# Kernel tuning notes

Measured on AMD Instinct MI355X. Metric: run time of the kernel, lower is better.

## Reference

```python
import math
import jax, jax.numpy as jnp
from jax import lax
import numpy as np

D_MODEL = 1024
BATCH = 8
SEQ = 2048
DEPTH = 2

MEM_LEN = 256
EPS = 1e-6

SB_HEADS = 8
SB_HD = 64
SB_W = SB_HEADS * SB_HD
SB_BLOCK = 128

DN_HEADS = 4
DN_HD = 128
DN_W = DN_HEADS * DN_HD
DN_CONV = 4
DN_CHUNK = 64

RET_HEADS = 4
RET_QK_HD = 64
RET_V_HD = 128
RET_QK_W = RET_HEADS * RET_QK_HD
RET_V_W = RET_HEADS * RET_V_HD
RET_CHUNK = 128
ROPE_BASE = 10000.0

MEM_HEADS = 4
MEM_HD = 64
MEM_W = MEM_HEADS * MEM_HD

N_BRANCH = 4

IN_SPLITS = (SB_W, SB_W, SB_W, SB_W,
             DN_W, DN_W, DN_W, DN_W, DN_HEADS, DN_HEADS,
             RET_QK_W, RET_QK_W, RET_V_W, RET_V_W,
             MEM_W,
             N_BRANCH * D_MODEL)
IN_COLS = sum(IN_SPLITS)


def rmsnorm(x, g):
    xf = x.astype(jnp.float32)
    y = xf * lax.rsqrt(jnp.mean(xf * xf, axis=-1, keepdims=True) + EPS) * g.astype(jnp.float32)
    return y.astype(x.dtype)


def l2norm(x):
    return x * lax.rsqrt(jnp.sum(x * x, axis=-1, keepdims=True) + EPS)


def split_heads(t, n_heads):
    b, s, _ = t.shape
    return t.reshape(b, s, n_heads, -1).transpose(0, 2, 1, 3)


def merge_heads(t):
    b, h, s, d = t.shape
    return t.transpose(0, 2, 1, 3).reshape(b, s, h * d)


def stick_breaking_attention(q, k, v):
    s_len = q.shape[2]
    scale = SB_HD ** -0.5
    qf, kf, vf = q.astype(jnp.float32), k.astype(jnp.float32), v.astype(jnp.float32)
    outs = []
    for i in range(s_len // SB_BLOCK):
        q0, q1 = i * SB_BLOCK, (i + 1) * SB_BLOCK
        z = jnp.einsum('bhqd,bhkd->bhqk', qf[:, :, q0:q1], kf[:, :, :q1]) * scale
        t_idx = q0 + jnp.arange(SB_BLOCK)[:, None]
        s_idx = jnp.arange(q1)[None, :]
        causal = s_idx < t_idx
        log_stay = jnp.where(causal, jax.nn.log_sigmoid(-z), 0.0)
        after = lax.cumsum(log_stay, axis=3, reverse=True) - log_stay
        w = jnp.where(causal, jnp.exp(jax.nn.log_sigmoid(z) + after), 0.0)
        outs.append(jnp.einsum('bhqk,bhkd->bhqd', w, vf[:, :, :q1]))
    return jnp.concatenate(outs, axis=2).astype(q.dtype)


def causal_depthwise_conv(x, w):
    c = x.shape[-1]
    return lax.conv_general_dilated(
        x, w[:, None, :].astype(x.dtype), window_strides=(1,), padding=[(DN_CONV - 1, 0)],
        dimension_numbers=('NWC', 'WIO', 'NWC'), feature_group_count=c)


def gated_delta_rule(q, k, v, g, beta):
    out_dtype = v.dtype
    q, k, v = q.astype(jnp.float32), k.astype(jnp.float32), v.astype(jnp.float32)
    b, h, s_len, dk = q.shape
    dv = v.shape[-1]
    c = DN_CHUNK
    n = s_len // c
    q = q * dk ** -0.5

    def chunk(t):
        return t.reshape(b, h, n, c, *t.shape[3:])

    q, k, v, g, beta = chunk(q), chunk(k), chunk(v), chunk(g), chunk(beta)
    gc = jnp.cumsum(g, axis=-1)
    tril = jnp.tril(jnp.ones((c, c), bool))
    strict = jnp.tril(jnp.ones((c, c), bool), -1)
    decay = jnp.exp(jnp.where(tril, gc[..., :, None] - gc[..., None, :], -jnp.inf))
    k_beta = k * beta[..., None]
    v_beta = v * beta[..., None]
    lower = jnp.where(strict, jnp.einsum('bhncd,bhnmd->bhncm', k_beta, k) * decay, 0.0)
    eye = jnp.eye(c, dtype=jnp.float32)
    t_inv = lax.linalg.triangular_solve(eye + lower, jnp.broadcast_to(eye, lower.shape),
                                        left_side=True, lower=True, unit_diagonal=True)
    u = jnp.einsum('bhncm,bhnme->bhnce', t_inv, v_beta)
    w = jnp.einsum('bhncm,bhnmd->bhncd', t_inv, k_beta * jnp.exp(gc)[..., None])
    a_intra = jnp.where(tril, jnp.einsum('bhncd,bhnmd->bhncm', q, k) * decay, 0.0)

    def step(state, xs):
        q_c, k_c, u_c, w_c, a_c, g_c = xs
        v_new = u_c - jnp.einsum('bhcd,bhde->bhce', w_c, state)
        o = jnp.einsum('bhcd,bhde->bhce', q_c * jnp.exp(g_c)[..., None], state) \
            + jnp.einsum('bhcm,bhme->bhce', a_c, v_new)
        g_last = g_c[..., -1]
        state = state * jnp.exp(g_last)[..., None, None] + jnp.einsum(
            'bhcd,bhce->bhde', k_c * jnp.exp(g_last[..., None] - g_c)[..., None], v_new)
        return state, o

    xs = tuple(jnp.moveaxis(t, 2, 0) for t in (q, k, u, w, a_intra, gc))
    _, o = lax.scan(step, jnp.zeros((b, h, dk, dv), jnp.float32), xs)
    o = jnp.moveaxis(o, 0, 2).reshape(b, h, s_len, dv)
    return o.astype(out_dtype)


def rope(x, positions):
    half = x.shape[-1] // 2
    inv = ROPE_BASE ** (-jnp.arange(half, dtype=jnp.float32) / half)
    ang = positions[:, None, :, None].astype(jnp.float32) * inv
    cos, sin = jnp.cos(ang), jnp.sin(ang)
    xf = x.astype(jnp.float32)
    x1, x2 = xf[..., :half], xf[..., half:]
    return jnp.concatenate([x1 * cos - x2 * sin, x1 * sin + x2 * cos], axis=-1).astype(x.dtype)


def retention_chunkwise(q, k, v):
    out_dtype = v.dtype
    q, k, v = q.astype(jnp.float32), k.astype(jnp.float32), v.astype(jnp.float32)
    b, h, s_len, dk = q.shape
    dv = v.shape[-1]
    c = RET_CHUNK
    n = s_len // c
    k = k * dk ** -0.5
    log_gamma = jnp.log1p(-(2.0 ** (-5.0 - jnp.arange(h, dtype=jnp.float32))))
    idx = jnp.arange(c, dtype=jnp.float32)
    rel = idx[:, None] - idx[None, :]
    intra_decay = jnp.where(rel >= 0, jnp.exp(jnp.maximum(rel, 0.0) * log_gamma[:, None, None]), 0.0)
    cross_decay = jnp.exp((idx + 1.0) * log_gamma[:, None])
    state_decay = jnp.exp((c - 1.0 - idx) * log_gamma[:, None])
    chunk_decay = jnp.exp(c * log_gamma)

    def chunk(t):
        return jnp.moveaxis(t.reshape(b, h, n, c, t.shape[-1]), 2, 0)

    qc, kc, vc = chunk(q), chunk(k), chunk(v)
    scores = jnp.einsum('nbhcd,nbhmd->nbhcm', qc, kc) * intra_decay[None, None]
    o_intra = jnp.einsum('nbhcm,nbhme->nbhce', scores, vc)

    def step(state, xs):
        q_c, k_c, v_c = xs
        o_cross = jnp.einsum('bhcd,bhde->bhce', q_c, state) * cross_decay[None, :, :, None]
        state = state * chunk_decay[None, :, None, None] + jnp.einsum(
            'bhcd,bhce->bhde', k_c * state_decay[None, :, :, None], v_c)
        return state, o_cross

    _, o_cross = lax.scan(step, jnp.zeros((b, h, dk, dv), jnp.float32), (qc, kc, vc))
    o = jnp.moveaxis(o_intra + o_cross, 0, 2).reshape(b, h, s_len, dv)
    return o.astype(out_dtype)


def head_groupnorm(o, g):
    of = o.astype(jnp.float32)
    mu = jnp.mean(of, axis=-1, keepdims=True)
    var = jnp.mean(jnp.square(of - mu), axis=-1, keepdims=True)
    y = (of - mu) * lax.rsqrt(var + EPS) * g[None, :, None, :].astype(jnp.float32)
    return y.astype(o.dtype)


def memory_cross_attention(q, mem, mem_g, w_kv):
    mem_n = rmsnorm(mem, mem_g)
    kv = jnp.einsum('bmd,de->bme', mem_n, w_kv)
    km, vm = jnp.split(kv, 2, axis=-1)
    qh, kh, vh = split_heads(q, MEM_HEADS), split_heads(km, MEM_HEADS), split_heads(vm, MEM_HEADS)
    scores = jnp.einsum('bhsd,bhmd->bhsm', qh.astype(jnp.float32), kh.astype(jnp.float32)) * MEM_HD ** -0.5
    p = jax.nn.softmax(scores, axis=-1).astype(vh.dtype)
    return merge_heads(jnp.einsum('bhsm,bhmd->bhsd', p, vh))


def setup_inputs(seed: int = 0) -> dict:
    key = jax.random.key(seed)
    ks = jax.random.split(key, 24)
    f32 = jnp.float32

    def nrm(k, shape, scale):
        return jax.random.normal(k, shape, f32) * scale

    x = nrm(ks[0], (BATCH, SEQ, D_MODEL), 1.0)
    mem = nrm(ks[1], (BATCH, MEM_LEN, D_MODEL), 1.0)
    offset = jax.random.randint(ks[2], (BATCH, 1), 0, 4096, dtype=jnp.int32)
    positions = (offset + jnp.arange(SEQ, dtype=jnp.int32)[None, :]).astype(jnp.int32)

    norm_g = 1.0 + nrm(ks[3], (DEPTH, D_MODEL), 0.02)
    mem_norm_g = 1.0 + nrm(ks[4], (DEPTH, D_MODEL), 0.02)
    w_in = nrm(ks[5], (DEPTH, D_MODEL, IN_COLS), D_MODEL ** -0.5)
    b_gate = nrm(ks[6], (DEPTH, N_BRANCH * D_MODEL), 0.1)
    dn_conv_w = nrm(ks[7], (DEPTH, DN_CONV, 3 * DN_W), DN_CONV ** -0.5)
    dn_a_log = jnp.log(jax.random.uniform(ks[8], (DEPTH, DN_HEADS), f32, 1.0, 16.0))
    dt = jnp.exp(jax.random.uniform(ks[9], (DEPTH, DN_HEADS), f32, math.log(1e-3), math.log(1e-1)))
    dn_dt_bias = dt + jnp.log(-jnp.expm1(-dt))
    dn_norm_g = 1.0 + nrm(ks[10], (DEPTH, DN_HD), 0.02)
    ret_norm_g = 1.0 + nrm(ks[11], (DEPTH, RET_V_W), 0.02)
    w_mem_kv = nrm(ks[12], (DEPTH, D_MODEL, 2 * MEM_W), D_MODEL ** -0.5)
    w_br_sb = nrm(ks[13], (DEPTH, SB_W, D_MODEL), SB_W ** -0.5)
    w_br_dn = nrm(ks[14], (DEPTH, DN_W, D_MODEL), DN_W ** -0.5)
    w_br_ret = nrm(ks[15], (DEPTH, RET_V_W, D_MODEL), RET_V_W ** -0.5)
    w_br_mem = nrm(ks[16], (DEPTH, MEM_W, D_MODEL), MEM_W ** -0.5)
    w_out = nrm(ks[17], (DEPTH, D_MODEL, D_MODEL), D_MODEL ** -0.5)
    final_norm_g = 1.0 + nrm(ks[18], (D_MODEL,), 0.02)
    return {"x": x, "mem": mem, "positions": positions, "norm_g": norm_g,
            "mem_norm_g": mem_norm_g, "w_in": w_in, "b_gate": b_gate, "dn_conv_w": dn_conv_w,
            "dn_a_log": dn_a_log, "dn_dt_bias": dn_dt_bias, "dn_norm_g": dn_norm_g,
            "ret_norm_g": ret_norm_g, "w_mem_kv": w_mem_kv, "w_br_sb": w_br_sb,
            "w_br_dn": w_br_dn, "w_br_ret": w_br_ret, "w_br_mem": w_br_mem,
            "w_out": w_out, "final_norm_g": final_norm_g}


def reference(x, mem, positions, norm_g, mem_norm_g, w_in, b_gate, dn_conv_w, dn_a_log,
              dn_dt_bias, dn_norm_g, ret_norm_g, w_mem_kv, w_br_sb, w_br_dn, w_br_ret,
              w_br_mem, w_out, final_norm_g):
    b, s_len, _ = x.shape
    split_idx = np.cumsum(IN_SPLITS)[:-1].tolist()
    for l in range(DEPTH):
        h = rmsnorm(x, norm_g[l])
        proj = jnp.einsum('bsd,de->bse', h, w_in[l])
        (sb_q, sb_k, sb_v, sb_z,
         dn_q, dn_k, dn_v, dn_z, dn_a, dn_b,
         rt_q, rt_k, rt_v, rt_z,
         mem_q, gate_logits) = jnp.split(proj, split_idx, axis=-1)

        o_sb = stick_breaking_attention(split_heads(sb_q, SB_HEADS), split_heads(sb_k, SB_HEADS),
                                        split_heads(sb_v, SB_HEADS))
        o_sb = merge_heads(o_sb) * jax.nn.silu(sb_z)

        qkv = jax.nn.silu(causal_depthwise_conv(jnp.concatenate([dn_q, dn_k, dn_v], axis=-1), dn_conv_w[l]))
        cq, ck, cv = jnp.split(qkv, 3, axis=-1)
        cq = l2norm(split_heads(cq, DN_HEADS).astype(jnp.float32))
        ck = l2norm(split_heads(ck, DN_HEADS).astype(jnp.float32))
        cv = split_heads(cv, DN_HEADS)
        g_log = -jnp.exp(dn_a_log[l].astype(jnp.float32)) * jax.nn.softplus(
            dn_a.astype(jnp.float32) + dn_dt_bias[l].astype(jnp.float32))
        beta = jax.nn.sigmoid(dn_b.astype(jnp.float32))
        o_dn = gated_delta_rule(cq, ck, cv, g_log.transpose(0, 2, 1), beta.transpose(0, 2, 1))
        o_dn = merge_heads(rmsnorm(o_dn, dn_norm_g[l])) * jax.nn.silu(dn_z)

        rq = rope(split_heads(rt_q, RET_HEADS), positions)
        rk = rope(split_heads(rt_k, RET_HEADS), positions)
        o_rt = retention_chunkwise(rq, rk, split_heads(rt_v, RET_HEADS))
# ... rest of the reference not shown
```

## Files before the change

kernel.hip:

```cpp
#include <hip/hip_runtime.h>
#include <cstdio>
#include <cstdint>
#include <cmath>

#define LAS __attribute__((address_space(3)))
#define GAS __attribute__((address_space(1)))
#define DI __device__ __forceinline__
typedef unsigned short bf16_t;
typedef short bf16x8 __attribute__((ext_vector_type(8)));
typedef float f32x4 __attribute__((ext_vector_type(4)));
typedef unsigned u32x4 __attribute__((ext_vector_type(4)));
typedef unsigned u32x2 __attribute__((ext_vector_type(2)));

#ifndef MK_N_LAUNCHES
#define MK_N_LAUNCHES 1
#endif

constexpr int BATCH = 8, SEQ = 2048, D = 1024, T = BATCH * SEQ, DEPTH = 2, MEMLEN = 256;
constexpr int IN_COLS = 9992;
constexpr float EPS = 1e-6f;
constexpr int NPHASE = 14;

constexpr size_t MiB = 1u << 20;
constexpr size_t WS_CTL = 0, CTL_ZERO_BYTES = 1 * MiB;
// ... 9 lines not shown
constexpr size_t WS_VTSB = WS_R + 64 * MiB, WS_VTRT = WS_R + 80 * MiB;
constexpr size_t WS_SCR = WS_R + 64 * MiB;
constexpr size_t WS_DNI = 223 * MiB;
constexpr size_t WS_KVM = 295 * MiB;
constexpr size_t WS_ROPE = 299 * MiB;
constexpr size_t WS_AB = 303 * MiB;
constexpr size_t WS_GB = WS_AB + 512 * 1024;
constexpr size_t WS_SS = 304 * MiB;
constexpr size_t WS_END = 305 * MiB;
constexpr size_t WS_MEMN = WS_DNI;
constexpr int PLD = 1280, RALD = 1536, RBLD = 2048, SCRLD = 1024;
constexpr int P_DNZ = 0, P_MEMQ = 512, P_RTQ = 768, P_RTK = 1024;
constexpr int RB_SBQ = 0, RB_SBK = 512, RB_SBZ = 1024, RB_RTZ = 1536;
constexpr int RB_MERGED = 512;
constexpr int CW_BAR = 4096;
constexpr int CW_QUEUE = 64;

constexpr int RING_BYTES = 155648;
constexpr int LDSCTL_OFF = RING_BYTES, MISC_OFF = LDSCTL_OFF + 320, SPARE_OFF = LDSCTL_OFF + 1024;
constexpr int LDS_BYTES = 163840;
constexpr int NWAVES = 8, NTHREADS = 512;

DI unsigned f2bf(float f) { unsigned u = __builtin_bit_cast(unsigned, f); return (u + 0x7fffu + ((u >> 16) & 1u)) >> 16; }
DI unsigned pk2(float lo, float hi) { return f2bf(lo) | (f2bf(hi) << 16); }
DI float bf2f(unsigned short h) { return __builtin_bit_cast(float, (unsigned)h << 16); }
DI float bflo(unsigned w) { return __builtin_bit_cast(float, w << 16); }
DI float bfhi(unsigned w) { return __builtin_bit_cast(float, w & 0xffff0000u); }
DI float shx(float v, int m, int lane) { return __builtin_bit_cast(float, __builtin_amdgcn_ds_bpermute((lane ^ m) << 2, __builtin_bit_cast(int, v))); }
DI float wave_sum(float v, int lane) {
#pragma unroll
    for (int o = 1; o < 64; o <<= 1) v += shx(v, o, lane);
    return v;
}
DI float sigmoidf_(float x) { return 1.f / (1.f + __expf(-x)); }
DI float siluf_(float x) { return x / (1.f + __expf(-x)); }
DI int opaque_tid(int wv) { int lane; asm volatile("v_mbcnt_lo_u32_b32 %0, -1, 0\n\tv_mbcnt_hi_u32_b32 %0, -1, %0" : "=v"(lane)); return wv * 64 + lane; }
#define LDS_WAIT() asm volatile("s_waitcnt lgkmcnt(0)" ::: "memory")
#define VM_WAIT() asm volatile("s_waitcnt vmcnt(0)" ::: "memory")

#define XB_TMO      128
#define XB_XCNT(j)  (256  + 64 * (j))
#define XB_XSUB(j)  (1280 + 64 * (j))
#define XB_XGEN(j)  (2304 + 64 * (j))
#define XB_TOP      3328
#define XB_TOPGEN   3392
#define XCD_BAR_WORDS 3456
#define XB_SPIN_CAP (1u << 18)
DI unsigned xb_ld(unsigned* p)              { return __hip_atomic_load(p, __ATOMIC_RELAXED, __HIP_MEMORY_SCOPE_AGENT); }
DI unsigned xb_add(unsigned* p, unsigned v) { return __hip_atomic_fetch_add(p, v, __ATOMIC_RELAXED, __HIP_MEMORY_SCOPE_AGENT); }
DI unsigned xb_xcc_id() { return (unsigned)__builtin_amdgcn_s_getreg((3 << 11) | 20) & 0xFu; }
#define XB_SPIN(cond, bar) do { unsigned _sp = 0; while (cond) { __builtin_amdgcn_s_sleep(1); \
    if ((++_sp & 255u) == 0u) { if (xb_ld(&(bar)[XB_TMO])) break; if (_sp > XB_SPIN_CAP) { atomicAdd(&(bar)[XB_TMO], 1u); break; } } } } while (0)
struct XcdBarrier { unsigned* bar; unsigned x; volatile LAS unsigned* st; };
DI XcdBarrier xcd_barrier_post(unsigned* bar, volatile LAS unsigned* st, int wv) {
    XcdBarrier b; b.bar = bar; b.x = xb_xcc_id(); b.st = st;
    if (opaque_tid(wv) == 0) (void)xb_add(&bar[XB_XCNT(b.x)], 1u);
    return b;
}
// ... 421 lines not shown
            u.lda = inP ? PLD : RBLD; u.A = (inP ? P : R) + (size_t)pm * 256 * u.lda + acol; u.K = K; u.ldb = K; u.B = wbr + (size_t)pn * 256 * K;
            u.kind = gm::K_BRANCH;
        }
        return true;
    }
};
struct SchedP4 {
    int pm, pn, l; bool ok; unsigned char* ws;
    DI bool next(int i, gm::Unit& u) const {
        if (!ok || i >= 1) return false;
        u.A = (const bf16_t*)(ws + WS_R) + (size_t)pm * 256 * RBLD + RB_MERGED; u.lda = RBLD; u.K = 1024; u.ldb = 1024;
        u.B = (const bf16_t*)(ws + WS_WOUT) + ((size_t)l * 1024 + pn * 256) * 1024;
        u.pm = pm; u.pn = pn; u.kind = gm::K_OUT; u.sub = 0; u.l = l;
        return true;
    }
};

typedef float f32x16 __attribute__((ext_vector_type(16)));
typedef short s16x4 __attribute__((ext_vector_type(4)));
#define MFMA32(a, b, c) __builtin_amdgcn_mfma_f32_32x32x16_bf16((a), (b), (c), 0, 0, 0)
DI int crow(int reg, int hh) { return (reg & 3) + 8 * (reg >> 2) + 4 * hh; }
DI bf16x8 pack8(float a0, float a1, float a2, float a3, float a4, float a5, float a6, float a7) {
    u32x4 p;
    asm volatile("v_cvt_pk_bf16_f32 %0, %4, %5\n\tv_cvt_pk_bf16_f32 %1, %6, %7\n\tv_cvt_pk_bf16_f32 %2, %8, %9\n\tv_cvt_pk_bf16_f32 %3, %10, %11\n\ts_nop 1"
                 : "=&v"(p[0]), "=&v"(p[1]), "=&v"(p[2]), "=&v"(p[3]) : "v"(a0), "v"(a1), "v"(a2), "v"(a3), "v"(a4), "v"(a5), "v"(a6), "v"(a7));
    return __builtin_bit_cast(bf16x8, p);
}
DI bf16x8 pack8m(float a0, float a1, float a2, float a3, float a4, float a5, float a6, float a7) {
    u32x4 p;
    asm volatile("s_nop 15\n\ts_nop 3\n\tv_cvt_pk_bf16_f32 %0, %4, %5\n\tv_cvt_pk_bf16_f32 %1, %6, %7\n\tv_cvt_pk_bf16_f32 %2, %8, %9\n\tv_cvt_pk_bf16_f32 %3, %10, %11\n\ts_nop 1"
                 : "=&v"(p[0]), "=&v"(p[1]), "=&v"(p[2]), "=&v"(p[3]) : "v"(a0), "v"(a1), "v"(a2), "v"(a3), "v"(a4), "v"(a5), "v"(a6), "v"(a7));
    return __builtin_bit_cast(bf16x8, p);
}
namespace at {
constexpr int KST = 144, VST = 136;
constexpr int KT_BYTES = 64 * KST;
DI bf16x8 kfrag(LAS unsigned char* kt, int row, int ks, int hh) { return *(const LAS bf16x8*)(kt + row * KST + ks * 32 + hh * 16); }
DI bf16x8 vfrag(LAS unsigned char* vt, int row, int keyoff, int hh) {
    const LAS unsigned char* pp = vt + row * VST + (keyoff + 4 * hh) * 2;
    const u32x2 lo = *(const LAS u32x2*)pp, hi = *(const LAS u32x2*)(pp + 16);
    u32x4 r; r.x = lo.x; r.y = lo.y; r.z = hi.x; r.w = hi.y; return __builtin_bit_cast(bf16x8, r);
}
}

DI void mem_unit(int wv, int l, int unit) {
    const Frame F = mkframe(wv);
    unsigned char* ws = kargs()->ws; bf16_t* P = (bf16_t*)(ws + WS_P);
// ... 208 lines not shown
constexpr int GRP_BYTES = 71680, Q_OFF = 0, K_OFF = 17408, KT_OFF = 34816, VT_OFF = 53248, VEC_OFF = 143360, VEC_BYTES = 2048;
}

DI void dn_prep(int wv, int l, int pair) {
    const Frame F = mkframe(wv);
    const ArgsP ap = kargs();
    unsigned char* ws = ap->ws;
    const int lane = F.lane, r = lane & 31, hh = lane >> 5, grp = wv >> 2, gw = wv & 3, gt = F.tid & 255;
    const int hc = pair * 2 + grp, h = hc & 3, bn = hc >> 2, b = bn >> 5, n = bn & 31, t0 = b * SEQ + n * 64;
    LAS unsigned char* gb = F.lds + grp * dn::GRP_BYTES;
    LAS unsigned char* qimg = gb + dn::Q_OFF; LAS unsigned char* kimg = gb + dn::K_OFF; LAS unsigned char* ktimg = gb + dn::KT_OFF; LAS unsigned char* vtimg = gb + dn::VT_OFF;
    LAS float* vec = (LAS float*)(F.lds + dn::VEC_OFF + grp * dn::VEC_BYTES);
    LAS float* gcv = vec; LAS float* btv = vec + 64; LAS float* f1v = vec + 128; LAS float* f2v = vec + 192; LAS float* egv = vec + 256;
    unsigned char* blk = ws + WS_DNI + (size_t)hc * dn::HC_BYTES;
    const bf16_t* RA = (const bf16_t*)(ws + WS_R); const float* cw = ap->dn_conv_w + (size_t)l * 4 * 1536; const float* AB = (const float*)(ws + WS_AB);
    {
        const int g8 = gt & 15, ch = g8 * 8;
#pragma unroll 1
        for (int part = 0; part < 3; ++part) {
            const int col = part * 512 + h * 128 + ch;
            f32x4 wj[4][2];
#pragma unroll
            for (int j = 0; j < 4; ++j) { wj[j][0] = *(const f32x4*)(cw + j * 1536 + col); wj[j][1] = *(const f32x4*)(cw + j * 1536 + col + 4); }
#pragma unroll 1
            for (int k = 0; k < 4; ++k) {
                const int m = (gt >> 4) + 16 * k, t = t0 + m, sq = n * 64 + m;
                float a[8] = {0.f, 0.f, 0.f, 0.f, 0.f, 0.f, 0.f, 0.f};
#pragma unroll
                for (int j = 0; j < 4; ++j) if (sq - 3 + j >= 0) {
                    const u32x4 x = *(const u32x4*)(RA + (size_t)(t - 3 + j) * RALD + col);
                    a[0] += wj[j][0].x * bflo(x.x); a[1] += wj[j][0].y * bfhi(x.x); a[2] += wj[j][0].z * bflo(x.y); a[3] += wj[j][0].w * bfhi(x.y);
                    a[4] += wj[j][1].x * bflo(x.z); a[5] += wj[j][1].y * bfhi(x.z); a[6] += wj[j][1].z * bflo(x.w); a[7] += wj[j][1].w * bfhi(x.w);
                }
                float ssq = 0.f;
#pragma unroll
                for (int i = 0; i < 8; ++i) { a[i] = siluf_(a[i]); ssq += a[i] * a[i]; }
                if (part < 2) {
                    ssq += shx(ssq, 1, lane); ssq += shx(ssq, 2, lane); ssq += shx(ssq, 4, lane); ssq += shx(ssq, 8, lane);
                    const float rn = rsqrtf(ssq + EPS);
#pragma unroll
                    for (int i = 0; i < 8; ++i) a[i] *= rn;
                } else {
                    const float beta = sigmoidf_(AB[(size_t)t * 8 + 4 + h]);
#pragma unroll
                    for (int i = 0; i < 8; ++i) a[i] *= beta;
                }
                const u32x4 pk = (u32x4){pk2(a[0], a[1]), pk2(a[2], a[3]), pk2(a[4], a[5]), pk2(a[6], a[7])};
                if (part == 0) {
                    *(LAS u32x4*)(qimg + m * dn::QST + ch * 2) = pk;
                    if (g8 == 0) { const float xa = AB[(size_t)t * 8 + h] + ap->dn_dt_bias[l * 4 + h]; const float sp = xa > 20.f ? xa : log1pf(__expf(xa));
                        gcv[m] = -__expf(ap->dn_a_log[l * 4 + h]) * sp; btv[m] = sigmoidf_(AB[(size_t)t * 8 + 4 + h]); }
                } else {
                    if (part == 1) *(LAS u32x4*)(kimg + m * dn::QST + ch * 2) = pk;
                    LAS unsigned char* timg = (part == 1 ? ktimg : vtimg) + m * 2;
#pragma unroll
                    for (int i = 0; i < 8; ++i) *(LAS unsigned short*)(timg + (ch + i) * dn::TST) = (unsigned short)f2bf(a[i]);
                }
            }
        }
    }
    __syncthreads();
    if (gw == 0) {
        float gc = gcv[lane];
#pragma unroll
        for (int off = 1; off < 64; off <<= 1) { const float o = shx(gc, 0, lane - off < 0 ? lane : lane - off) ; gc += (lane >= off) ? o : 0.f; }
        const float glast = shx(gc, 0, 63);
        const float eg = __expf(gc);
        gcv[lane] = gc; f1v[lane] = btv[lane] * eg; f2v[lane] = __expf(glast - gc); egv[lane] = eg * 0.08838834764831845f;
        if (lane == 0) ((float*)(ws + WS_GB))[hc] = __expf(glast);
    }
    __syncthreads();
    f32x16 Lt = {0.f, 0.f, 0.f, 0.f, 0.f, 0.f, 0.f, 0.f, 0.f, 0.f, 0.f, 0.f, 0.f, 0.f, 0.f, 0.f};
    if (gw < 3) {
        {
            const int ct = gw == 0 ? 0 : 1, mt = gw == 2 ? 1 : 0;
            f32x16 acc = {0.f, 0.f, 0.f, 0.f, 0.f, 0.f, 0.f, 0.f, 0.f, 0.f, 0.f, 0.f, 0.f, 0.f, 0.f, 0.f};
#pragma unroll
            for (int ks = 0; ks < 8; ++ks) acc = MFMA32(*(const LAS bf16x8*)(kimg + (32 * ct + r) * dn::QST + ks * 32 + hh * 16), *(const LAS bf16x8*)(kimg + (32 * mt + r) * dn::QST + ks * 32 + hh * 16), acc);
            const int m = 32 * mt + r; const float gm = gcv[m];
// ... 55 lines not shown
        for (int ct = 0; ct < 2; ++ct) {
            f32x16 acc = {0.f, 0.f, 0.f, 0.f, 0.f, 0.f, 0.f, 0.f, 0.f, 0.f, 0.f, 0.f, 0.f, 0.f, 0.f, 0.f};
#pragma unroll
            for (int s4 = 0; s4 < 4; ++s4) acc = MFMA32(afr[s4], *(const LAS bf16x8*)(timg + (32 * ct + r) * dn::TST + s4 * 32 + hh * 16), acc);
#pragma unroll
            for (int s2 = 0; s2 < 2; ++s2) *(bf16x8*)(blk + dn::OFF_W + ((ct * 4 + gw) * 2 + s2) * 1024 + lane * 16) = pack8m(acc[8 * s2], acc[8 * s2 + 1], acc[8 * s2 + 2], acc[8 * s2 + 3], acc[8 * s2 + 4], acc[8 * s2 + 5], acc[8 * s2 + 6], acc[8 * s2 + 7]);
        }
#pragma unroll
        for (int ct = 0; ct < 2; ++ct) {
            f32x16 acc = {0.f, 0.f, 0.f, 0.f, 0.f, 0.f, 0.f, 0.f, 0.f, 0.f, 0.f, 0.f, 0.f, 0.f, 0.f, 0.f};
#pragma unroll
            for (int s4 = 0; s4 < 4; ++s4) acc = MFMA32(*(const LAS bf16x8*)(timg + (32 * ct + r) * dn::TST + s4 * 32 + hh * 16), *(const LAS bf16x8*)(vtimg + (32 * gw + r) * dn::TST + s4 * 32 + hh * 16), acc);
#pragma unroll
            for (int s2 = 0; s2 < 2; ++s2) *(bf16x8*)(blk + dn::OFF_U + ((ct * 4 + gw) * 2 + s2) * 1024 + lane * 16) = pack8m(acc[8 * s2], acc[8 * s2 + 1], acc[8 * s2 + 2], acc[8 * s2 + 3], acc[8 * s2 + 4], acc[8 * s2 + 5], acc[8 * s2 + 6], acc[8 * s2 + 7]);
        }
    }
    __syncthreads();
}

DI void dn_scan(int wv, int l, int bh) {
    const Frame F = mkframe(wv);
    const ArgsP ap = kargs();
    unsigned char* ws = ap->ws; bf16_t* P = (bf16_t*)(ws + WS_P);
    const int lane = F.lane, hh = lane >> 5, b = bh >> 2, h = bh & 3;
    const float* GL = (const float*)(ws + WS_GB);
    LAS float* part = (LAS float*)(F.lds + 2 * dn::HC_BYTES);
    LAS float* gnl = part + 512;
    if (F.tid < 128) gnl[F.tid] = ap->dn_norm_g[l * 128 + F.tid];
    const size_t hc_stride = 4 * (size_t)dn::HC_BYTES;
    const unsigned char* blk0 = ws + WS_DNI + ((size_t)(b * 32) * 4 + h) * dn::HC_BYTES;
#define DN_LOAD(nn, pbuf) do { const unsigned char* src_ = blk0 + (size_t)(nn) * hc_stride; \
        _Pragma("unroll") for (int i_ = 0; i_ < 9; ++i_) { const int pc_ = wv * 9 + i_; \
            __builtin_amdgcn_global_load_lds((const unsigned*)(src_ + pc_ * 1024 + lane * 16), (LAS unsigned*)(F.lds + (pbuf) * dn::HC_BYTES + pc_ * 1024), 16, 0, 0); } } while (0)
    DN_LOAD(0, 0);
    f32x16 S[4];
#pragma unroll
    for (int i = 0; i < 4; ++i) S[i] = (f32x16){0.f, 0.f, 0.f, 0.f, 0.f, 0.f, 0.f, 0.f, 0.f, 0.f, 0.f, 0.f, 0.f, 0.f, 0.f, 0.f};
    u32x4 held[4];
#pragma unroll
    for (int i = 0; i < 4; ++i) held[i] = (u32x4){0u, 0u, 0u, 0u};
    __syncthreads();
#define DN_FINAL(nn) do { const int par_ = (nn) & 1; const f32x4 p4_ = *(const LAS f32x4*)(part + (par_ * 64 + lane) * 4); \
        const float rs_ = rsqrtf(((p4_.x + p4_.y) + (p4_.z + p4_.w)) * (1.f / 128.f) + EPS); \
        bf16_t* zp_ = P + (size_t)(b * SEQ + (nn) * 64 + lane) * PLD + P_DNZ + h * 128 + 32 * wv; \
        _Pragma("unroll") for (int q_ = 0; q_ < 4; ++q_) { const u32x4 zz_ = *(const u32x4*)(zp_ + 8 * q_); const f32x4 ga_ = *(const LAS f32x4*)(gnl + 32 * wv + 8 * q_), gb_ = *(const LAS f32x4*)(gnl + 32 * wv + 8 * q_ + 4); \
            u32x4 w_; \
            w_.x = pk2(bflo(held[q_].x) * rs_ * ga_.x * siluf_(bflo(zz_.x)), bfhi(held[q_].x) * rs_ * ga_.y * siluf_(bfhi(zz_.x))); \
            w_.y = pk2(bflo(held[q_].y) * rs_ * ga_.z * siluf_(bflo(zz_.y)), bfhi(held[q_].y) * rs_ * ga_.w * siluf_(bfhi(zz_.y))); \
            w_.z = pk2(bflo(held[q_].z) * rs_ * gb_.x * siluf_(bflo(zz_.z)), bfhi(held[q_].z) * rs_ * gb_.y * siluf_(bfhi(zz_.z))); \
            w_.w = pk2(bflo(held[q_].w) * rs_ * gb_.z * siluf_(bflo(zz_.w)), bfhi(held[q_].w) * rs_ * gb_.w * siluf_(bfhi(zz_.w))); \
            *(u32x4*)(zp_ + 8 * q_) = w_; } } while (0)
    for (int n = 0; n < 32; ++n) {
        const int pbuf = n & 1;
        LAS unsigned char* buf = F.lds + pbuf * dn::HC_BYTES;
        if (n > 0 && wv < 4) DN_FINAL(n - 1);
        if (n + 1 < 32) DN_LOAD(n + 1, pbuf ^ 1);
        if (wv < 4) {
            const float dec = GL[(size_t)(b * 32 + n) * 4 + h];
            f32x16 vn[2], o[2];
#pragma unroll
            for (int ct = 0; ct < 2; ++ct) {
                o[ct] = (f32x16){0.f, 0.f, 0.f, 0.f, 0.f, 0.f, 0.f, 0.f, 0.f, 0.f, 0.f, 0.f, 0.f, 0.f, 0.f, 0.f};
#pragma unroll
                for (int s2 = 0; s2 < 2; ++s2) { const u32x4 x = *(const LAS u32x4*)(buf + dn::OFF_U + ((ct * 4 + wv) * 2 + s2) * 1024 + lane * 16);
                    vn[ct][8 * s2] = bflo(x.x); vn[ct][8 * s2 + 1] = bfhi(x.x); vn[ct][8 * s2 + 2] = bflo(x.y); vn[ct][8 * s2 + 3] = bfhi(x.y);
                    vn[ct][8 * s2 + 4] = bflo(x.z); vn[ct][8 * s2 + 5] = bfhi(x.z); vn[ct][8 * s2 + 6] = bflo(x.w); vn[ct][8 * s2 + 7] = bfhi(x.w); }
            }
#pragma unroll
            for (int tau = 0; tau < 4; ++tau)
#pragma unroll
                for (int s2 = 0; s2 < 2; ++s2) {
                    const bf16x8 sf = pack8m(S[tau][8 * s2], S[tau][8 * s2 + 1], S[tau][8 * s2 + 2], S[tau][8 * s2 + 3], S[tau][8 * s2 + 4], S[tau][8 * s2 + 5], S[tau][8 * s2 + 6], S[tau][8 * s2 + 7]);
#pragma unroll
                    for (int ct = 0; ct < 2; ++ct) {
                        vn[ct] = MFMA32(*(const LAS bf16x8*)(buf + dn::OFF_W + ((ct * 4 + tau) * 2 + s2) * 1024 + lane * 16), sf, vn[ct]);
                        o[ct] = MFMA32(*(const LAS bf16x8*)(buf + dn::OFF_QG + ((ct * 4 + tau) * 2 + s2) * 1024 + lane * 16), sf, o[ct]);
                    }
                }
#pragma unroll
            for (int tau = 0; tau < 4; ++tau) S[tau] = S[tau] * dec;
#pragma unroll
            for (int cm = 0; cm < 2; ++cm)
#pragma unroll
                for (int s2 = 0; s2 < 2; ++s2) {
                    const bf16x8 vf = pack8m(vn[cm][8 * s2], vn[cm][8 * s2 + 1], vn[cm][8 * s2 + 2], vn[cm][8 * s2 + 3], vn[cm][8 * s2 + 4], vn[cm][8 * s2 + 5], vn[cm][8 * s2 + 6], vn[cm][8 * s2 + 7]);
#pragma unroll
                    for (int ct = cm; ct < 2; ++ct) o[ct] = MFMA32(*(const LAS bf16x8*)(buf + dn::OFF_AI + ((ct * 2 + cm) * 2 + s2) * 1024 + lane * 16), vf, o[ct]);
#pragma unroll
                    for (int tau = 0; tau < 4; ++tau) S[tau] = MFMA32(*(const LAS bf16x8*)(buf + dn::OFF_KD + ((tau * 2 + cm) * 2 + s2) * 1024 + lane * 16), vf, S[tau]);
                }
            LDS_WAIT(); asm volatile("" ::: "memory");
#pragma unroll
            for (int ct = 0; ct < 2; ++ct)
#pragma unroll
                for (int i = 0; i < 16; ++i) { const int c = 32 * ct + crow(i, hh), q = c >> 4;
                    *(LAS unsigned short*)(buf + dn::OFF_U + (((q >> 1) * 4 + wv) * 2 + (q & 1)) * 1024 + (c & 15) * 64 + (lane & 31) * 2) = (unsigned short)f2bf(o[ct][i]); }
            LDS_WAIT(); asm volatile("" ::: "memory");
            { const int q = lane >> 4; const LAS unsigned char* rp = buf + dn::OFF_U + (((q >> 1) * 4 + wv) * 2 + (q & 1)) * 1024 + (lane & 15) * 64;
                float ssq = 0.f;
#pragma unroll
                for (int i = 0; i < 4; ++i) { held[i] = *(const LAS u32x4*)(rp + 16 * i);
                    ssq += bflo(held[i].x) * bflo(held[i].x) + bfhi(held[i].x) * bfhi(held[i].x) + bflo(held[i].y) * bflo(held[i].y) + bfhi(held[i].y) * bfhi(held[i].y)
                         + bflo(held[i].z) * bflo(held[i].z) + bfhi(held[i].z) * bfhi(held[i].z) + bflo(held[i].w) * bflo(held[i].w) + bfhi(held[i].w) * bfhi(held[i].w); }
                part[(pbuf * 64 + lane) * 4 + wv] = ssq; }
        }
        VM_WAIT(); __syncthreads();
    }
    if (wv < 4) DN_FINAL(31);
    __syncthreads();
#undef DN_LOAD
#undef DN_FINAL
}

DI void final_norm(int wv) {
    const Frame F = mkframe(wv);
    const ArgsP ap = kargs();
    const float* ss = (const float*)(ap->ws + WS_SS);
    for (int m = F.gw; m < T; m += F.NGW) {
        const f32x4 s = *(const f32x4*)(ss + (size_t)m * 4); const float rs = rsqrtf(((s.x + s.y) + (s.z + s.w)) * (1.f / D) + EPS);
        f32x4* xr = (f32x4*)(ap->out + (size_t)m * D) + F.lane; const f32x4* gr = (const f32x4*)ap->final_norm_g + F.lane;
#pragma unroll
        for (int j = 0; j < 4; ++j) { const f32x4 v = xr[64 * j], g = gr[64 * j]; xr[64 * j] = v * rs * g; }
    }
}

__global__ void __launch_bounds__(NTHREADS, 2) mk_fwd(Args args) {
    extern __shared__ __attribute__((aligned(16))) unsigned char lds_raw[];
    LAS unsigned char* const lds = (LAS unsigned char*)lds_raw;
    volatile LAS unsigned* MISC = (volatile LAS unsigned*)(lds + MISC_OFF);
    const int wv = __builtin_amdgcn_readfirstlane((int)threadIdx.x >> 6);
    { const int t0 = opaque_tid(wv); for (int u = t0; u < (LDS_BYTES - LDSCTL_OFF) / 4; u += NTHREADS) ((LAS unsigned*)(lds + LDSCTL_OFF))[u] = 0u; }
    __syncthreads();
    const int G = gridDim.x;
    XcdBarrier bar; bar.bar = (unsigned*)(args.ws + WS_CTL) + CW_BAR + args.li * XCD_BAR_WORDS; bar.x = 0; bar.st = nullptr;
    if (args.ph_hi - args.ph_lo > 1) bar = xcd_barrier_post(bar.bar, MISC + 8, wv);
#define IN(k) (kargs()->ph_lo <= (k) && (k) < kargs()->ph_hi)
#define SEAM(k) do { if (IN(k) && IN((k) + 1)) xcd_barrier(bar, wv); } while (0)
#define MK_EPI(E) gm::Epi E; E.ws = kargs()->ws; E.xin = nullptr; E.xout = nullptr; E.b_gate = nullptr; E.gnext = nullptr; E.spare = (LAS float*)(lds + SPARE_OFF);

#if !defined(ONLY_PH) || ONLY_PH == 0
    if (IN(0)) { p0_prologue(wv); }
#endif
    SEAM(0);

    for (int l = 0; l < DEPTH; ++l) {
        const int pb = 1 + 6 * l;
#if !defined(ONLY_PH) || ONLY_PH == 1
        if (IN(pb)) { MK_EPI(E); SchedP1 S; S.ord.init(64, 12, G, (int)blockIdx.x); S.ws = kargs()->ws; S.l = l; S.half = 0; S.c = (int)blockIdx.x; S.with_kvm = (l == 0);
            gm::gemm_phase(lds, wv, S, E); }
#endif
        SEAM(pb);
#if !defined(ONLY_PH) || ONLY_PH == 2
        if (IN(pb + 1)) {
            ret_rope_prep(wv);
            for (int pair = (int)blockIdx.x; pair < 512; pair += G) dn_prep(wv, l, pair);
            for (int unit = (int)blockIdx.x; unit < 256; unit += G) mem_unit(wv, l, unit);
 }
#endif
        SEAM(pb + 1);
#if !defined(ONLY_PH) || ONLY_PH == 3
        if (IN(pb + 2)) { MK_EPI(E); SchedP1 S; S.ord.init(64, 12, G, (int)blockIdx.x); S.ws = kargs()->ws; S.l = l; S.half = 1; S.c = (int)blockIdx.x; S.with_kvm = false;
            gm::gemm_phase(lds, wv, S, E); }
#endif
        SEAM(pb + 2);
#if !defined(ONLY_PH) || ONLY_PH == 4
        if (IN(pb + 3)) {
            const int wg = (int)blockIdx.x;
            if (wg < 32) dn_scan(wv, l, wg);
            unsigned* head = (unsigned*)(kargs()->ws + WS_CTL) + CW_QUEUE + 64 * l;
            volatile LAS unsigned* qslot = (volatile LAS unsigned*)(lds + MISC_OFF + 64);
            for (;;) {
                if (opaque_tid(wv) == 0) qslot[0] = __hip_atomic_fetch_add(head, 1u, __ATOMIC_RELAXED, __HIP_MEMORY_SCOPE_AGENT);
                __syncthreads();
                const int unit = (int)qslot[0];
                __syncthreads();
                if (unit >= 768) break;
                if (unit < 256) attn_unit<1>(wv, l, unit); else attn_unit<0>(wv, l, unit - 256);
            }
        }
#endif
        SEAM(pb + 3);
#if !defined(ONLY_PH) || ONLY_PH == 5
        if (IN(pb + 4)) { MK_EPI(E); gm::TileOrder ord; ord.init(64, 4, G, (int)blockIdx.x); SchedP3 S; S.ok = ord.tile(0, S.pm, S.pn); S.l = l; S.ws = kargs()->ws; E.b_gate = kargs()->b_gate;
            gm::gemm_phase(lds, wv, S, E); }
#endif
        SEAM(pb + 4);
#if !defined(ONLY_PH) || ONLY_PH == 6
        if (IN(pb + 5)) { MK_EPI(E); gm::TileOrder ord; ord.init(64, 4, G, (int)blockIdx.x); SchedP4 S; S.ok = ord.tile(0, S.pm, S.pn); S.l = l; S.ws = kargs()->ws;
            E.gnext = (l + 1 < DEPTH) ? kargs()->norm_g + (size_t)(l + 1) * D : nullptr;
            E.xout = kargs()->out; E.xin = (l == 0) ? kargs()->x : (const float*)kargs()->out;
            gm::gemm_phase(lds, wv, S, E); }
#endif
        SEAM(pb + 5);
    }
#if !defined(ONLY_PH) || ONLY_PH == 13
    if (IN(13)) final_norm(wv);
#endif
#undef IN
#undef SEAM
#undef MK_EPI
}

extern "C" void kernel_launch(void* const* d_in, const int* in_sizes, int n_in, void* d_out, int out_size, void* d_ws, size_t ws_size, hipStream_t stream) {
    static int grid = 0;
    if (grid == 0) {
        if (n_in != 19 || out_size != T * D || ws_size < WS_END) { fprintf(stderr, "kernel_launch: unexpected problem (n_in %d, out %d, ws %zu)\n", n_in, out_size, ws_size); grid = -1; return; }
        int dev = 0, cus = 0, per_cu = 0;
// ... 24 lines not shown
```

Baseline: 1.860 ms.

## Split DeltaNet scan into compute and epilogue wave groups with software pipeline

Restructures the gated DeltaNet scan so waves 0-3 do the MFMA recurrence while waves 4-7 handle the RMSnorm/silu epilogue and z loads for earlier chunks, pipelined over 34 steps. Chunk loads are spread across all eight waves, and the per-chunk decay values are staged in LDS. The change also switches bf16 packing to the hardware v_cvt_pk instruction, uses fast exp2/rcp for sigmoid and silu, and preloads the conv inputs in dn_prep. A PROBE_DUP_GEMM debug path is added but is off by default. Fast-math sigmoid and hardware rounding may differ slightly numerically.

```diff
diff --git a/kernel.hip b/kernel.hip
--- a/kernel.hip
+++ b/kernel.hip
@@ -55,7 +55,7 @@
 constexpr int NWAVES = 8, NTHREADS = 512;
 
 DI unsigned f2bf(float f) { unsigned u = __builtin_bit_cast(unsigned, f); return (u + 0x7fffu + ((u >> 16) & 1u)) >> 16; }
-DI unsigned pk2(float lo, float hi) { return f2bf(lo) | (f2bf(hi) << 16); }
+DI unsigned pk2(float lo, float hi) { unsigned r; asm("s_nop 0\n\tv_cvt_pk_bf16_f32 %0, %1, %2" : "=v"(r) : "v"(lo), "v"(hi)); return r; }
 DI float bf2f(unsigned short h) { return __builtin_bit_cast(float, (unsigned)h << 16); }
 DI float bflo(unsigned w) { return __builtin_bit_cast(float, w << 16); }
 DI float bfhi(unsigned w) { return __builtin_bit_cast(float, w & 0xffff0000u); }
@@ -65,8 +65,8 @@
     for (int o = 1; o < 64; o <<= 1) v += shx(v, o, lane);
     return v;
 }
-DI float sigmoidf_(float x) { return 1.f / (1.f + __expf(-x)); }
-DI float siluf_(float x) { return x / (1.f + __expf(-x)); }
+DI float sigmoidf_(float x) { return __builtin_amdgcn_rcpf(1.f + __builtin_amdgcn_exp2f(x * -1.4426950408889634f)); }
+DI float siluf_(float x) { return x * __builtin_amdgcn_rcpf(1.f + __builtin_amdgcn_exp2f(x * -1.4426950408889634f)); }
 DI int opaque_tid(int wv) { int lane; asm volatile("v_mbcnt_lo_u32_b32 %0, -1, 0\n\tv_mbcnt_hi_u32_b32 %0, -1, %0" : "=v"(lane)); return wv * 64 + lane; }
 #define LDS_WAIT() asm volatile("s_waitcnt lgkmcnt(0)" ::: "memory")
 #define VM_WAIT() asm volatile("s_waitcnt vmcnt(0)" ::: "memory")
@@ -534,7 +534,7 @@
 DI int crow(int reg, int hh) { return (reg & 3) + 8 * (reg >> 2) + 4 * hh; }
 DI bf16x8 pack8(float a0, float a1, float a2, float a3, float a4, float a5, float a6, float a7) {
     u32x4 p;
-    asm volatile("v_cvt_pk_bf16_f32 %0, %4, %5\n\tv_cvt_pk_bf16_f32 %1, %6, %7\n\tv_cvt_pk_bf16_f32 %2, %8, %9\n\tv_cvt_pk_bf16_f32 %3, %10, %11\n\ts_nop 1"
+    asm volatile("s_nop 0\n\tv_cvt_pk_bf16_f32 %0, %4, %5\n\tv_cvt_pk_bf16_f32 %1, %6, %7\n\tv_cvt_pk_bf16_f32 %2, %8, %9\n\tv_cvt_pk_bf16_f32 %3, %10, %11\n\ts_nop 1"
                  : "=&v"(p[0]), "=&v"(p[1]), "=&v"(p[2]), "=&v"(p[3]) : "v"(a0), "v"(a1), "v"(a2), "v"(a3), "v"(a4), "v"(a5), "v"(a6), "v"(a7));
     return __builtin_bit_cast(bf16x8, p);
 }
@@ -789,13 +789,17 @@
             f32x4 wj[4][2];
 #pragma unroll
             for (int j = 0; j < 4; ++j) { wj[j][0] = *(const f32x4*)(cw + j * 1536 + col); wj[j][1] = *(const f32x4*)(cw + j * 1536 + col + 4); }
-#pragma unroll 1
+            u32x4 xr[4][4];
+#pragma unroll
+            for (int k = 0; k < 4; ++k)
+#pragma unroll
+                for (int j = 0; j < 4; ++j) { const int m = (gt >> 4) + 16 * k; xr[k][j] = (n * 64 + m - 3 + j >= 0) ? *(const u32x4*)(RA + (size_t)(t0 + m - 3 + j) * RALD + col) : (u32x4){0u, 0u, 0u, 0u}; }
+#pragma unroll
             for (int k = 0; k < 4; ++k) {
-                const int m = (gt >> 4) + 16 * k, t = t0 + m, sq = n * 64 + m;
+                const int m = (gt >> 4) + 16 * k, t = t0 + m;
                 float a[8] = {0.f, 0.f, 0.f, 0.f, 0.f, 0.f, 0.f, 0.f};
 #pragma unroll
-                for (int j = 0; j < 4; ++j) if (sq - 3 + j >= 0) {
-                    const u32x4 x = *(const u32x4*)(RA + (size_t)(t - 3 + j) * RALD + col);
+                for (int j = 0; j < 4; ++j) { const u32x4 x = xr[k][j];
                     a[0] += wj[j][0].x * bflo(x.x); a[1] += wj[j][0].y * bfhi(x.x); a[2] += wj[j][0].z * bflo(x.y); a[3] += wj[j][0].w * bfhi(x.y);
                     a[4] += wj[j][1].x * bflo(x.z); a[5] += wj[j][1].y * bfhi(x.z); a[6] += wj[j][1].z * bflo(x.w); a[7] += wj[j][1].w * bfhi(x.w);
                 }
@@ -820,8 +824,10 @@
                 } else {
                     if (part == 1) *(LAS u32x4*)(kimg + m * dn::QST + ch * 2) = pk;
                     LAS unsigned char* timg = (part == 1 ? ktimg : vtimg) + m * 2;
-#pragma unroll
-                    for (int i = 0; i < 8; ++i) *(LAS unsigned short*)(timg + (ch + i) * dn::TST) = (unsigned short)f2bf(a[i]);
+                    *(LAS unsigned short*)(timg + (ch + 0) * dn::TST) = (unsigned short)pk.x; *(LAS unsigned short*)(timg + (ch + 1) * dn::TST) = (unsigned short)(pk.x >> 16);
+                    *(LAS unsigned short*)(timg + (ch + 2) * dn::TST) = (unsigned short)pk.y; *(LAS unsigned short*)(timg + (ch + 3) * dn::TST) = (unsigned short)(pk.y >> 16);
+                    *(LAS unsigned short*)(timg + (ch + 4) * dn::TST) = (unsigned short)pk.z; *(LAS unsigned short*)(timg + (ch + 5) * dn::TST) = (unsigned short)(pk.z >> 16);
+                    *(LAS unsigned short*)(timg + (ch + 6) * dn::TST) = (unsigned short)pk.w; *(LAS unsigned short*)(timg + (ch + 7) * dn::TST) = (unsigned short)(pk.w >> 16);
                 }
             }
         }
@@ -923,94 +929,108 @@
     const Frame F = mkframe(wv);
     const ArgsP ap = kargs();
     unsigned char* ws = ap->ws; bf16_t* P = (bf16_t*)(ws + WS_P);
-    const int lane = F.lane, hh = lane >> 5, b = bh >> 2, h = bh & 3;
-    const float* GL = (const float*)(ws + WS_GB);
+    const int lane = F.lane, hh = lane >> 5, b = bh >> 2, h = bh & 3, w4 = wv & 3;
     LAS float* part = (LAS float*)(F.lds + 2 * dn::HC_BYTES);
     LAS float* gnl = part + 512;
+    LAS float* decs = gnl + 128;
     if (F.tid < 128) gnl[F.tid] = ap->dn_norm_g[l * 128 + F.tid];
+    if (F.tid < 32) decs[F.tid] = ((const float*)(ws + WS_GB))[(size_t)(b * 32 + F.tid) * 4 + h];
     const size_t hc_stride = 4 * (size_t)dn::HC_BYTES;
     const unsigned char* blk0 = ws + WS_DNI + ((size_t)(b * 32) * 4 + h) * dn::HC_BYTES;
+#define DN_PIECE(src_, pbuf, pc_) __builtin_amdgcn_global_load_lds((const unsigned*)((src_) + (pc_) * 1024 + lane * 16), (LAS unsigned*)(F.lds + (pbuf) * dn::HC_BYTES + (pc_) * 1024), 16, 0, 0)
 #define DN_LOAD(nn, pbuf) do { const unsigned char* src_ = blk0 + (size_t)(nn) * hc_stride; \
-        _Pragma("unroll") for (int i_ = 0; i_ < 9; ++i_) { const int pc_ = wv * 9 + i_; \
-            __builtin_amdgcn_global_load_lds((const unsigned*)(src_ + pc_ * 1024 + lane * 16), (LAS unsigned*)(F.lds + (pbuf) * dn::HC_BYTES + pc_ * 1024), 16, 0, 0); } } while (0)
+        if (wv < 4) { _Pragma("unroll") for (int i_ = 0; i_ < 9; ++i_) DN_PIECE(src_, pbuf, wv * 9 + i_); } \
+        else { _Pragma("unroll") for (int i_ = 0; i_ < 5; ++i_) DN_PIECE(src_, pbuf, 36 + 5 * w4 + i_); \
+               DN_PIECE(src_, pbuf, 56 + 2 * w4); DN_PIECE(src_, pbuf, 57 + 2 * w4); DN_PIECE(src_, pbuf, 64 + 2 * w4); DN_PIECE(src_, pbuf, 65 + 2 * w4); } } while (0)
     DN_LOAD(0, 0);
     f32x16 S[4];
 #pragma unroll
     for (int i = 0; i < 4; ++i) S[i] = (f32x16){0.f, 0.f, 0.f, 0.f, 0.f, 0.f, 0.f, 0.f, 0.f, 0.f, 0.f, 0.f, 0.f, 0.f, 0.f, 0.f};
-    u32x4 held[4];
-#pragma unroll
-    for (int i = 0; i < 4; ++i) held[i] = (u32x4){0u, 0u, 0u, 0u};
-    __syncthreads();
-#define DN_FINAL(nn) do { const int par_ = (nn) & 1; const f32x4 p4_ = *(const LAS f32x4*)(part + (par_ * 64 + lane) * 4); \
-        const float rs_ = rsqrtf(((p4_.x + p4_.y) + (p4_.z + p4_.w)) * (1.f / 128.f) + EPS); \
-        bf16_t* zp_ = P + (size_t)(b * SEQ + (nn) * 64 + lane) * PLD + P_DNZ + h * 128 + 32 * wv; \
-        _Pragma("unroll") for (int q_ = 0; q_ < 4; ++q_) { const u32x4 zz_ = *(const u32x4*)(zp_ + 8 * q_); const f32x4 ga_ = *(const LAS f32x4*)(gnl + 32 * wv + 8 * q_), gb_ = *(const LAS f32x4*)(gnl + 32 * wv + 8 * q_ + 4); \
-            u32x4 w_; \
-            w_.x = pk2(bflo(held[q_].x) * rs_ * ga_.x * siluf_(bflo(zz_.x)), bfhi(held[q_].x) * rs_ * ga_.y * siluf_(bfhi(zz_.x))); \
-            w_.y = pk2(bflo(held[q_].y) * rs_ * ga_.z * siluf_(bflo(zz_.y)), bfhi(held[q_].y) * rs_ * ga_.w * siluf_(bfhi(zz_.y))); \
-            w_.z = pk2(bflo(held[q_].z) * rs_ * gb_.x * siluf_(bflo(zz_.z)), bfhi(held[q_].z) * rs_ * gb_.y * siluf_(bfhi(zz_.z))); \
-            w_.w = pk2(bflo(held[q_].w) * rs_ * gb_.z * siluf_(bflo(zz_.w)), bfhi(held[q_].w) * rs_ * gb_.w * siluf_(bfhi(zz_.w))); \
-            *(u32x4*)(zp_ + 8 * q_) = w_; } } while (0)
-    for (int n = 0; n < 32; ++n) {
-        const int pbuf = n & 1;
+    u32x4 heldO[4], zO[4];
+#pragma unroll
+    for (int i = 0; i < 4; ++i) { heldO[i] = (u32x4){0u, 0u, 0u, 0u}; zO[i] = heldO[i]; }
+    VM_WAIT(); __syncthreads();
+    for (int k = 0; k < 34; ++k) {
+        const int pbuf = k & 1;
         LAS unsigned char* buf = F.lds + pbuf * dn::HC_BYTES;
-        if (n > 0 && wv < 4) DN_FINAL(n - 1);
-        if (n + 1 < 32) DN_LOAD(n + 1, pbuf ^ 1);
         if (wv < 4) {
-            const float dec = GL[(size_t)(b * 32 + n) * 4 + h];
-            f32x16 vn[2], o[2];
-#pragma unroll
-            for (int ct = 0; ct < 2; ++ct) {
-                o[ct] = (f32x16){0.f, 0.f, 0.f, 0.f, 0.f, 0.f, 0.f, 0.f, 0.f, 0.f, 0.f, 0.f, 0.f, 0.f, 0.f, 0.f};
-#pragma unroll
-                for (int s2 = 0; s2 < 2; ++s2) { const u32x4 x = *(const LAS u32x4*)(buf + dn::OFF_U + ((ct * 4 + wv) * 2 + s2) * 1024 + lane * 16);
-                    vn[ct][8 * s2] = bflo(x.x); vn[ct][8 * s2 + 1] = bfhi(x.x); vn[ct][8 * s2 + 2] = bflo(x.y); vn[ct][8 * s2 + 3] = bfhi(x.y);
-                    vn[ct][8 * s2 + 4] = bflo(x.z); vn[ct][8 * s2 + 5] = bfhi(x.z); vn[ct][8 * s2 + 6] = bflo(x.w); vn[ct][8 * s2 + 7] = bfhi(x.w); }
+            if (k + 1 < 32) DN_LOAD(k + 1, pbuf ^ 1);
+            if (k < 32) {
+                const float dec = decs[k];
+                f32x16 vn[2], o[2];
+#pragma unroll
+                for (int ct = 0; ct < 2; ++ct) {
+                    o[ct] = (f32x16){0.f, 0.f, 0.f, 0.f, 0.f, 0.f, 0.f, 0.f, 0.f, 0.f, 0.f, 0.f, 0.f, 0.f, 0.f, 0.f};
+#pragma unroll
+                    for (int s2 = 0; s2 < 2; ++s2) { const u32x4 x = *(const LAS u32x4*)(buf + dn::OFF_U + ((ct * 4 + wv) * 2 + s2) * 1024 + lane * 16);
+                        vn[ct][8 * s2] = bflo(x.x); vn[ct][8 * s2 + 1] = bfhi(x.x); vn[ct][8 * s2 + 2] = bflo(x.y); vn[ct][8 * s2 + 3] = bfhi(x.y);
+                        vn[ct][8 * s2 + 4] = bflo(x.z); vn[ct][8 * s2 + 5] = bfhi(x.z); vn[ct][8 * s2 + 6] = bflo(x.w); vn[ct][8 * s2 + 7] = bfhi(x.w); }
+                }
+#pragma unroll
+                for (int tau = 0; tau < 4; ++tau)
+#pragma unroll
+                    for (int s2 = 0; s2 < 2; ++s2) {
+                        const bf16x8 sf = pack8m(S[tau][8 * s2], S[tau][8 * s2 + 1], S[tau][8 * s2 + 2], S[tau][8 * s2 + 3], S[tau][8 * s2 + 4], S[tau][8 * s2 + 5], S[tau][8 * s2 + 6], S[tau][8 * s2 + 7]);
+#pragma unroll
+                        for (int ct = 0; ct < 2; ++ct) {
+                            vn[ct] = MFMA32(*(const LAS bf16x8*)(buf + dn::OFF_W + ((ct * 4 + tau) * 2 + s2) * 1024 + lane * 16), sf, vn[ct]);
+                            o[ct] = MFMA32(*(const LAS bf16x8*)(buf + dn::OFF_QG + ((ct * 4 + tau) * 2 + s2) * 1024 + lane * 16), sf, o[ct]);
+                        }
+                    }
+#pragma unroll
+                for (int tau = 0; tau < 4; ++tau) S[tau] = S[tau] * dec;
+#pragma unroll
+                for (int cm = 0; cm < 2; ++cm)
+#pragma unroll
+                    for (int s2 = 0; s2 < 2; ++s2) {
+                        const bf16x8 vf = pack8m(vn[cm][8 * s2], vn[cm][8 * s2 + 1], vn[cm][8 * s2 + 2], vn[cm][8 * s2 + 3], vn[cm][8 * s2 + 4], vn[cm][8 * s2 + 5], vn[cm][8 * s2 + 6], vn[cm][8 * s2 + 7]);
+#pragma unroll
+                        for (int ct = cm; ct < 2; ++ct) o[ct] = MFMA32(*(const LAS bf16x8*)(buf + dn::OFF_AI + ((ct * 2 + cm) * 2 + s2) * 1024 + lane * 16), vf, o[ct]);
+#pragma unroll
+                        for (int tau = 0; tau < 4; ++tau) S[tau] = MFMA32(*(const LAS bf16x8*)(buf + dn::OFF_KD + ((tau * 2 + cm) * 2 + s2) * 1024 + lane * 16), vf, S[tau]);
+                    }
+                LDS_WAIT(); __builtin_amdgcn_sched_barrier(0); asm volatile("s_nop 15\n\ts_nop 3" ::: "memory"); __builtin_amdgcn_sched_barrier(0);
+#pragma unroll
+                for (int ct = 0; ct < 2; ++ct)
+#pragma unroll
+                    for (int i = 0; i < 16; i += 2) { const int c = 32 * ct + crow(i, hh), q = c >> 4; const unsigned u2 = pk2(o[ct][i], o[ct][i + 1]);
+                        LAS unsigned char* wp = buf + dn::OFF_U + (((q >> 1) * 4 + wv) * 2 + (q & 1)) * 1024 + (c & 15) * 64 + (lane & 31) * 2;
+                        *(LAS unsigned short*)wp = (unsigned short)u2; *(LAS unsigned short*)(wp + 64) = (unsigned short)(u2 >> 16); }
             }
-#pragma unroll
-            for (int tau = 0; tau < 4; ++tau)
-#pragma unroll
-                for (int s2 = 0; s2 < 2; ++s2) {
-                    const bf16x8 sf = pack8m(S[tau][8 * s2], S[tau][8 * s2 + 1], S[tau][8 * s2 + 2], S[tau][8 * s2 + 3], S[tau][8 * s2 + 4], S[tau][8 * s2 + 5], S[tau][8 * s2 + 6], S[tau][8 * s2 + 7]);
-#pragma unroll
-                    for (int ct = 0; ct < 2; ++ct) {
-                        vn[ct] = MFMA32(*(const LAS bf16x8*)(buf + dn::OFF_W + ((ct * 4 + tau) * 2 + s2) * 1024 + lane * 16), sf, vn[ct]);
-                        o[ct] = MFMA32(*(const LAS bf16x8*)(buf + dn::OFF_QG + ((ct * 4 + tau) * 2 + s2) * 1024 + lane * 16), sf, o[ct]);
-                    }
-                }
-#pragma unroll
-            for (int tau = 0; tau < 4; ++tau) S[tau] = S[tau] * dec;
-#pragma unroll
-            for (int cm = 0; cm < 2; ++cm)
-#pragma unroll
-                for (int s2 = 0; s2 < 2; ++s2) {
-                    const bf16x8 vf = pack8m(vn[cm][8 * s2], vn[cm][8 * s2 + 1], vn[cm][8 * s2 + 2], vn[cm][8 * s2 + 3], vn[cm][8 * s2 + 4], vn[cm][8 * s2 + 5], vn[cm][8 * s2 + 6], vn[cm][8 * s2 + 7]);
-#pragma unroll
-                    for (int ct = cm; ct < 2; ++ct) o[ct] = MFMA32(*(const LAS bf16x8*)(buf + dn::OFF_AI + ((ct * 2 + cm) * 2 + s2) * 1024 + lane * 16), vf, o[ct]);
-#pragma unroll
-                    for (int tau = 0; tau < 4; ++tau) S[tau] = MFMA32(*(const LAS bf16x8*)(buf + dn::OFF_KD + ((tau * 2 + cm) * 2 + s2) * 1024 + lane * 16), vf, S[tau]);
-                }
+        } else {
+            if (k >= 2) {
+                const int nn = k - 2; const f32x4 p4 = *(const LAS f32x4*)(part + ((nn & 1) * 64 + lane) * 4);
+                const float rs = rsqrtf(((p4.x + p4.y) + (p4.z + p4.w)) * (1.f / 128.f) + EPS);
+                bf16_t* zp = P + (size_t)(b * SEQ + nn * 64 + lane) * PLD + P_DNZ + h * 128 + 32 * w4;
+#pragma unroll
+                for (int q = 0; q < 4; ++q) { const u32x4 zz = zO[q], hv = heldO[q]; const f32x4 ga = *(const LAS f32x4*)(gnl + 32 * w4 + 8 * q), gb = *(const LAS f32x4*)(gnl + 32 * w4 + 8 * q + 4);
+                    u32x4 wo;
+                    wo.x = pk2(bflo(hv.x) * rs * ga.x * siluf_(bflo(zz.x)), bfhi(hv.x) * rs * ga.y * siluf_(bfhi(zz.x)));
+                    wo.y = pk2(bflo(hv.y) * rs * ga.z * siluf_(bflo(zz.y)), bfhi(hv.y) * rs * ga.w * siluf_(bfhi(zz.y)));
+                    wo.z = pk2(bflo(hv.z) * rs * gb.x * siluf_(bflo(zz.z)), bfhi(hv.z) * rs * gb.y * siluf_(bfhi(zz.z)));
+                    wo.w = pk2(bflo(hv.w) * rs * gb.z * siluf_(bflo(zz.w)), bfhi(hv.w) * rs * gb.w * siluf_(bfhi(zz.w)));
+                    *(u32x4*)(zp + 8 * q) = wo; }
+            }
+            if (k >= 1 && k <= 32) {
+                const int nn = k - 1; LAS unsigned char* pb = F.lds + (nn & 1) * dn::HC_BYTES;
+                const int q = lane >> 4; const LAS unsigned char* rp = pb + dn::OFF_U + (((q >> 1) * 4 + w4) * 2 + (q & 1)) * 1024 + (lane & 15) * 64;
+                float ssq = 0.f;
+#pragma unroll
+                for (int i = 0; i < 4; ++i) { const u32x4 hv = *(const LAS u32x4*)(rp + 16 * i); heldO[i] = hv;
+                    ssq += bflo(hv.x) * bflo(hv.x) + bfhi(hv.x) * bfhi(hv.x) + bflo(hv.y) * bflo(hv.y) + bfhi(hv.y) * bfhi(hv.y)
+                         + bflo(hv.z) * bflo(hv.z) + bfhi(hv.z) * bfhi(hv.z) + bflo(hv.w) * bflo(hv.w) + bfhi(hv.w) * bfhi(hv.w); }
+                part[((nn & 1) * 64 + lane) * 4 + w4] = ssq;
+                const bf16_t* zp = P + (size_t)(b * SEQ + nn * 64 + lane) * PLD + P_DNZ + h * 128 + 32 * w4;
+#pragma unroll
+                for (int i = 0; i < 4; ++i) zO[i] = *(const u32x4*)(zp + 8 * i);
+            }
             LDS_WAIT(); asm volatile("" ::: "memory");
-#pragma unroll
-            for (int ct = 0; ct < 2; ++ct)
-#pragma unroll
-                for (int i = 0; i < 16; ++i) { const int c = 32 * ct + crow(i, hh), q = c >> 4;
-                    *(LAS unsigned short*)(buf + dn::OFF_U + (((q >> 1) * 4 + wv) * 2 + (q & 1)) * 1024 + (c & 15) * 64 + (lane & 31) * 2) = (unsigned short)f2bf(o[ct][i]); }
-            LDS_WAIT(); asm volatile("" ::: "memory");
-            { const int q = lane >> 4; const LAS unsigned char* rp = buf + dn::OFF_U + (((q >> 1) * 4 + wv) * 2 + (q & 1)) * 1024 + (lane & 15) * 64;
-                float ssq = 0.f;
-#pragma unroll
-                for (int i = 0; i < 4; ++i) { held[i] = *(const LAS u32x4*)(rp + 16 * i);
-                    ssq += bflo(held[i].x) * bflo(held[i].x) + bfhi(held[i].x) * bfhi(held[i].x) + bflo(held[i].y) * bflo(held[i].y) + bfhi(held[i].y) * bfhi(held[i].y)
-                         + bflo(held[i].z) * bflo(held[i].z) + bfhi(held[i].z) * bfhi(held[i].z) + bflo(held[i].w) * bflo(held[i].w) + bfhi(held[i].w) * bfhi(held[i].w); }
-                part[(pbuf * 64 + lane) * 4 + wv] = ssq; }
+            if (k + 1 < 32) DN_LOAD(k + 1, pbuf ^ 1);
         }
         VM_WAIT(); __syncthreads();
     }
-    if (wv < 4) DN_FINAL(31);
-    __syncthreads();
 #undef DN_LOAD
-#undef DN_FINAL
+#undef DN_PIECE
 }
 
 DI void final_norm(int wv) {
@@ -1048,7 +1068,11 @@
         const int pb = 1 + 6 * l;
 #if !defined(ONLY_PH) || ONLY_PH == 1
         if (IN(pb)) { MK_EPI(E); SchedP1 S; S.ord.init(64, 12, G, (int)blockIdx.x); S.ws = kargs()->ws; S.l = l; S.half = 0; S.c = (int)blockIdx.x; S.with_kvm = (l == 0);
-            gm::gemm_phase(lds, wv, S, E); }
+            gm::gemm_phase(lds, wv, S, E);
+#ifdef PROBE_DUP_GEMM
+            xcd_barrier(bar, wv); gm::gemm_phase(lds, wv, S, E);
+#endif
+            }
 #endif
         SEAM(pb);
 #if !defined(ONLY_PH) || ONLY_PH == 2
@@ -1061,7 +1085,11 @@
         SEAM(pb + 1);
 #if !defined(ONLY_PH) || ONLY_PH == 3
         if (IN(pb + 2)) { MK_EPI(E); SchedP1 S; S.ord.init(64, 12, G, (int)blockIdx.x); S.ws = kargs()->ws; S.l = l; S.half = 1; S.c = (int)blockIdx.x; S.with_kvm = false;
-            gm::gemm_phase(lds, wv, S, E); }
+            gm::gemm_phase(lds, wv, S, E);
+#ifdef PROBE_DUP_GEMM
+            xcd_barrier(bar, wv); gm::gemm_phase(lds, wv, S, E);
+#endif
+            }
 #endif
         SEAM(pb + 2);
 #if !defined(ONLY_PH) || ONLY_PH == 4
@@ -1083,7 +1111,11 @@
         SEAM(pb + 3);
 #if !defined(ONLY_PH) || ONLY_PH == 5
         if (IN(pb + 4)) { MK_EPI(E); gm::TileOrder ord; ord.init(64, 4, G, (int)blockIdx.x); SchedP3 S; S.ok = ord.tile(0, S.pm, S.pn); S.l = l; S.ws = kargs()->ws; E.b_gate = kargs()->b_gate;
-            gm::gemm_phase(lds, wv, S, E); }
+            gm::gemm_phase(lds, wv, S, E);
+#ifdef PROBE_DUP_GEMM
+            xcd_barrier(bar, wv); gm::gemm_phase(lds, wv, S, E);
+#endif
+            }
 #endif
         SEAM(pb + 4);
 #if !defined(ONLY_PH) || ONLY_PH == 6
```

After: 1.642 ms. -11.7%, faster.
